# Kernel optimization log

Measured on AMD Instinct MI355X. Metric: run time of the kernel, lower is better.

The kernel has to match this reference:

```python
"""Two layers of a hybrid decoder trunk with parallel head groups (Hymba-style).

Each layer applies sandwich-normalised sub-layers:
  x = x + RMSNorm_post(W_out [mLSTM | sliding-window GQA with sinks | differential attention](RMSNorm_pre(x) W_in))
  x = x + RMSNorm_post(squared-ReLU MLP(RMSNorm_pre(x)))
One combined input projection W_in supplies the columns of all three head groups.
Every mixer is causal.

Input  x: (BATCH, SEQ, D_MODEL) float32
Output  : (BATCH, SEQ, D_MODEL)
"""
import math
import jax, jax.numpy as jnp
from jax import lax

D_MODEL = 1024
BATCH = 8
SEQ = 8192
DEPTH = 2

HEAD_DIM = 64
M_HEADS = 4
M_DIM = 64
CONV_WIDTH = 4
CHUNK = 128
S_HEADS = 8
S_KV_HEADS = 2
WINDOW = 128
D_HEADS = 4
D_QK = 32
D_V = 64
Q_BLOCK = 128
ROPE_THETA = 10000.0
D_FF = 4 * D_MODEL
EPS = 1e-6

M_WIDTH = M_HEADS * M_DIM
S_WIDTH = S_HEADS * HEAD_DIM
S_KV_WIDTH = S_KV_HEADS * HEAD_DIM
D_QK_WIDTH = D_HEADS * 2 * D_QK
D_WIDTH = D_HEADS * D_V
MIX_WIDTH = M_WIDTH + S_WIDTH + D_WIDTH
SPLIT_SIZES = (M_WIDTH, M_WIDTH, M_WIDTH, M_WIDTH, M_HEADS, M_HEADS,
               S_WIDTH, S_KV_WIDTH, S_KV_WIDTH,
               D_QK_WIDTH, D_QK_WIDTH, D_WIDTH)
IN_WIDTH = sum(SPLIT_SIZES)


def rms_norm(x, g):
    xf = x.astype(jnp.float32)
    y = xf * lax.rsqrt(jnp.mean(xf * xf, axis=-1, keepdims=True) + EPS)
    return (y * g.astype(jnp.float32)).astype(x.dtype)


def rope(x, pos):
    d = x.shape[-1]
    half = d // 2
    inv = ROPE_THETA ** (-jnp.arange(half, dtype=jnp.float32) * 2.0 / d)
    ang = pos.astype(jnp.float32)[:, None] * inv[None, :]
    cos = jnp.cos(ang)[None, :, None, :]
    sin = jnp.sin(ang)[None, :, None, :]
    xf = x.astype(jnp.float32)
    x1, x2 = xf[..., :half], xf[..., half:]
    return jnp.concatenate([x1 * cos - x2 * sin, x2 * cos + x1 * sin], axis=-1).astype(x.dtype)


def split_columns(z):
    parts = []
    start = 0
    for size in SPLIT_SIZES:
        parts.append(z[..., start:start + size])
        start += size
    return parts


def causal_conv(x, w, b):
    K = w.shape[0]
    S = x.shape[1]
    xp = jnp.pad(x, ((0, 0), (K - 1, 0), (0, 0)))
    y = xp[:, 0:S, :] * w[0]
    for j in range(1, K):
        y = y + xp[:, j:j + S, :] * w[j]
    return y + b


def mlstm_chunkwise(q, k, v, i_pre, f_pre):
    """Stabilised mLSTM, chunkwise-parallel. q,k,v: (B,S,H,D); i_pre,f_pre: (B,S,H).
    C_t = f_t C_{t-1} + i_t v_t k_t^T, n_t = f_t n_{t-1} + i_t k_t,
    h~_t = C_t q_t / max(|n_t . q_t|, 1), i_t = exp(i_pre), f_t = sigmoid(f_pre).
    Returns h~: (B,S,H,D) float32."""
    B, S, H, D = q.shape
    L = CHUNK
    nC = S // L
    qf = q.astype(jnp.float32)
    kf = k.astype(jnp.float32) * (D ** -0.5)
    vf = v.astype(jnp.float32)
    logf = jax.nn.log_sigmoid(f_pre.astype(jnp.float32))
    ig = i_pre.astype(jnp.float32)

    def to_chunks(a):
        a = a.reshape((B, nC, L, H) + a.shape[3:])
        return jnp.moveaxis(a, (1, 3), (0, 2))

    causal = jnp.tril(jnp.ones((L, L), dtype=bool))

    def step(carry, xs):
        C, n, m = carry
        qc, kc, vc, ic, fc = xs
        b = jnp.cumsum(fc, axis=-1)
        dmat = b[..., :, None] - b[..., None, :] + ic[..., None, :]
        dmat = jnp.where(causal, dmat, -jnp.inf)
        inter = b + m[..., None]
        m_t = jnp.maximum(inter, jnp.max(dmat, axis=-1))
        w_intra = jnp.exp(dmat - m_t[..., None])
        sc = jnp.einsum('bhtd,bhsd->bhts', qc, kc) * w_intra
        a_inter = jnp.exp(inter - m_t)
        num = (a_inter[..., None] * jnp.einsum('bhvk,bhtk->bhtv', C, qc)
               + jnp.einsum('bhts,bhsv->bhtv', sc, vc))
        den = a_inter * jnp.einsum('bhk,bhtk->bht', n, qc) + jnp.sum(sc, axis=-1)
        h = num / jnp.maximum(jnp.abs(den), jnp.exp(-m_t))[..., None]
        b_last = b[..., -1]
        g = b_last[..., None] - b + ic
        m_new = jnp.maximum(b_last + m, jnp.max(g, axis=-1))
        w_state = jnp.exp(g - m_new[..., None])
        decay = jnp.exp(b_last + m - m_new)
        C_new = decay[..., None, None] * C + jnp.einsum('bhs,bhsv,bhsk->bhvk', w_state, vc, kc)
        n_new = decay[..., None] * n + jnp.einsum('bhs,bhsk->bhk', w_state, kc)
        return (C_new, n_new, m_new), h

    init = (jnp.zeros((B, H, D, D), jnp.float32),
            jnp.zeros((B, H, D), jnp.float32),
            jnp.zeros((B, H), jnp.float32))
    xs = (to_chunks(qf), to_chunks(kf), to_chunks(vf), to_chunks(ig), to_chunks(logf))
    _, h = lax.scan(step, init, xs)
    return jnp.moveaxis(h, (0, 2), (1, 3)).reshape(B, S, H, D)


def sliding_window_gqa(q, k, v, sinks):
    """Causal sliding-window GQA with per-head sink logits, banded blocks of WINDOW queries.
    q: (B,S,Hq,D), k,v: (B,S,Hkv,D), sinks: (Hq,). Key j visible to query t iff 0 <= t-j < WINDOW."""
    B, S, Hq, D = q.shape
    Hkv = k.shape[2]
    G = Hq // Hkv
    W = WINDOW
    nB = S // W
    qb = q.reshape(B, nB, W, Hkv, G, D)

    def band(a):
        ab = a.reshape(B, nB, W, Hkv, D)
        prev = jnp.pad(ab, ((0, 0), (1, 0), (0, 0), (0, 0), (0, 0)))[:, :-1]
        return jnp.concatenate([prev, ab], axis=2)

    kb, vb = band(k), band(v)
    s = jnp.einsum('bnqhgd,bnkhd->bnhgqk', qb, kb).astype(jnp.float32) * (D ** -0.5)
    qpos = jnp.arange(W)[:, None] + W
    kpos = jnp.arange(2 * W)[None, :]
    rel = qpos - kpos
    valid = (rel >= 0) & (rel < W)
    valid = valid[None] & ((jnp.arange(nB)[:, None, None] > 0) | (kpos[None] >= W))
    s = jnp.where(valid[None, :, None, None], s, -jnp.inf)
    sink = sinks.astype(jnp.float32).reshape(Hkv, G)[None, None, :, :, None]
    mx = jnp.maximum(jnp.max(s, axis=-1), sink)
    e = jnp.exp(s - mx[..., None])
    denom = jnp.sum(e, axis=-1) + jnp.exp(sink - mx)
    p = e / denom[..., None]
    o = jnp.einsum('bnhgqk,bnkhd->bnqhgd', p.astype(v.dtype), vb)
    return o.reshape(B, S, Hq, D)


def differential_attention(q, k, v, lam):
    """Causal differential attention over 128-query blocks.
    q,k: (B,S,H,2,Dqk), v: (B,S,H,Dv), lam: scalar. out = (softmax(q1k1) - lam softmax(q2k2)) v."""
    B, S, H, _, Dk = q.shape
    nQ = S // Q_BLOCK
    qb = jnp.moveaxis(q.reshape(B, nQ, Q_BLOCK, H, 2, Dk), 1, 0)
    kpos = jnp.arange(S)

    def block(args):
        qblk, i = args
        s = jnp.einsum('bqhmd,bkhmd->bhmqk', qblk, k).astype(jnp.float32) * (Dk ** -0.5)
        qpos = i * Q_BLOCK + jnp.arange(Q_BLOCK)
        s = jnp.where(kpos[None, :] <= qpos[:, None], s, -jnp.inf)
        p = jax.nn.softmax(s, axis=-1)
        a = p[:, :, 0] - lam * p[:, :, 1]
        return jnp.einsum('bhqk,bkhd->bqhd', a.astype(v.dtype), v)

    o = lax.map(block, (qb, jnp.arange(nQ)))
    return jnp.moveaxis(o, 0, 1).reshape(B, S, H, v.shape[-1])


def hybrid_layer(x, layer_idx, w_in, conv_w, conv_b, i_bias, f_bias, m_norm_g, sinks,
                 lam_q1, lam_k1, lam_q2, lam_k2, sub_g, w_out, w_up, w_down,
                 g_pre_mix, g_post_mix, g_pre_mlp, g_post_mlp):
    B, S, _ = x.shape
    pos = jnp.arange(S)
    h = rms_norm(x, g_pre_mix)
    z = h @ w_in
    mq, mk, mv, mo, mi, mf, sq, sk, sv, dq, dk, dv = split_columns(z)

    qk = jax.nn.silu(causal_conv(jnp.concatenate([mq, mk], axis=-1), conv_w, conv_b))
    m_q = qk[..., :M_WIDTH].reshape(B, S, M_HEADS, M_DIM)
    m_k = qk[..., M_WIDTH:].reshape(B, S, M_HEADS, M_DIM)
    m_v = mv.reshape(B, S, M_HEADS, M_DIM)
    h_m = mlstm_chunkwise(m_q, m_k, m_v, mi + i_bias, mf + f_bias)
    h_m = rms_norm(h_m, m_norm_g.reshape(M_HEADS, M_DIM)).reshape(B, S, M_WIDTH)
    out_m = (jax.nn.sigmoid(mo.astype(jnp.float32)) * h_m).astype(x.dtype)

    s_q = rope(sq.reshape(B, S, S_HEADS, HEAD_DIM), pos)
    s_k = rope(sk.reshape(B, S, S_KV_HEADS, HEAD_DIM), pos)
    s_v = sv.reshape(B, S, S_KV_HEADS, HEAD_DIM)
    out_s = sliding_window_gqa(s_q, s_k, s_v, sinks).reshape(B, S, S_WIDTH)

    d_q = rope(dq.reshape(B, S, D_HEADS * 2, D_QK), pos).reshape(B, S, D_HEADS, 2, D_QK)
    d_k = rope(dk.reshape(B, S, D_HEADS * 2, D_QK), pos).reshape(B, S, D_HEADS, 2, D_QK)
    d_v = dv.reshape(B, S, D_HEADS, D_V)
    lam_init = 0.8 - 0.6 * math.exp(-0.3 * layer_idx)
    lam = (jnp.exp(jnp.sum(lam_q1.astype(jnp.float32) * lam_k1.astype(jnp.float32)))
           - jnp.exp(jnp.sum(lam_q2.astype(jnp.float32) * lam_k2.astype(jnp.float32)))
           + lam_init)
    o_d = differential_attention(d_q, d_k, d_v, lam)
    out_d = (rms_norm(o_d, sub_g) * (1.0 - lam_init)).reshape(B, S, D_WIDTH).astype(x.dtype)

    mix = jnp.concatenate([out_m, out_s.astype(x.dtype), out_d], axis=-1) @ w_out
    x = x + rms_norm(mix, g_post_mix)

    h2 = rms_norm(x, g_pre_mlp)
    u = jnp.square(jax.nn.relu(h2 @ w_up))
    x = x + rms_norm(u @ w_down, g_post_mlp)
    return x


def setup_inputs(seed: int = 0) -> dict:
    key = jax.random.key(seed)
    ks = jax.random.split(key, 21)
    f32 = jnp.float32

    def nrm(k, shape, scale):
        return jax.random.normal(k, shape, f32) * scale

    def gain(k, shape):
        return 1.0 + 0.02 * jax.random.normal(k, shape, f32)

    return {
        'x': jax.random.normal(ks[0], (BATCH, SEQ, D_MODEL), f32),
        'w_in': nrm(ks[1], (DEPTH, D_MODEL, IN_WIDTH), D_MODEL ** -0.5),
        'conv_w': nrm(ks[2], (DEPTH, CONV_WIDTH, 2 * M_WIDTH), CONV_WIDTH ** -0.5),
        'conv_b': nrm(ks[3], (DEPTH, 2 * M_WIDTH), 0.01),
        'i_bias': nrm(ks[4], (DEPTH, M_HEADS), 0.1),
        'f_bias': 3.0 + nrm(ks[5], (DEPTH, M_HEADS), 0.5),
        'm_norm_g': gain(ks[6], (DEPTH, M_WIDTH)),
        'sinks': nrm(ks[7], (DEPTH, S_HEADS), 0.5),
        'lam_q1': nrm(ks[8], (DEPTH, D_QK), 0.1),
        'lam_k1': nrm(ks[9], (DEPTH, D_QK), 0.1),
        'lam_q2': nrm(ks[10], (DEPTH, D_QK), 0.1),
        'lam_k2': nrm(ks[11], (DEPTH, D_QK), 0.1),
        'sub_g': gain(ks[12], (DEPTH, D_V)),
        'w_out': nrm(ks[13], (DEPTH, MIX_WIDTH, D_MODEL), MIX_WIDTH ** -0.5),
        'w_up': nrm(ks[14], (DEPTH, D_MODEL, D_FF), D_MODEL ** -0.5),
        'w_down': nrm(ks[15], (DEPTH, D_FF, D_MODEL), D_FF ** -0.5),
        'g_pre_mix': gain(ks[16], (DEPTH, D_MODEL)),
        'g_post_mix': gain(ks[17], (DEPTH, D_MODEL)),
        'g_pre_mlp': gain(ks[18], (DEPTH, D_MODEL)),
        'g_post_mlp': gain(ks[19], (DEPTH, D_MODEL)),
    }


def reference(x, w_in, conv_w, conv_b, i_bias, f_bias, m_norm_g, sinks,
              lam_q1, lam_k1, lam_q2, lam_k2, sub_g, w_out, w_up, w_down,
              g_pre_mix, g_post_mix, g_pre_mlp, g_post_mlp):
    for l in range(DEPTH):
        x = hybrid_layer(x, l, w_in[l], conv_w[l], conv_b[l], i_bias[l], f_bias[l],
                         m_norm_g[l], sinks[l], lam_q1[l], lam_k1[l], lam_q2[l], lam_k2[l],
                         sub_g[l], w_out[l], w_up[l], w_down[l],
                         g_pre_mix[l], g_post_mix[l], g_pre_mlp[l], g_post_mlp[l])
    return x
```

## Files before the change

### kernel.hip

```cpp
#include <hip/hip_runtime.h>
#include <hip/hip_cooperative_groups.h>
#include <cstdio>
#include <cstdint>
namespace cg = cooperative_groups;

#ifndef PH_MASK
#define PH_MASK 0x3ff
#endif
#ifndef REP_MASK
#define REP_MASK 0
#endif
#ifndef ONE_LAUNCH
#define ONE_LAUNCH 1
#endif

#define LAS __attribute__((address_space(3)))
typedef unsigned short bf16_t;
typedef short bf16x8 __attribute__((ext_vector_type(8)));
typedef short s16x4 __attribute__((ext_vector_type(4)));
typedef float f32x4 __attribute__((ext_vector_type(4)));
typedef float f32x2 __attribute__((ext_vector_type(2)));
typedef float f32x16 __attribute__((ext_vector_type(16)));
typedef unsigned u32x4 __attribute__((ext_vector_type(4)));
typedef unsigned u32x2 __attribute__((ext_vector_type(2)));
typedef __bf16 bf16x2_t __attribute__((ext_vector_type(2)));
typedef LAS unsigned char* lds_t;

constexpr int BATCH = 8, SEQ = 8192, DM = 1024, FF = 4096, NTOK = BATCH * SEQ;
constexpr int INW = 2568, ZP = 2816;
constexpr int ZC_MQ = 0, ZC_MK = 256, ZC_MV = 512, ZC_MO = 768, ZC_SQ = 1024, ZC_SK = 1536, ZC_SV = 1664, ZC_DQ = 1792, ZC_DK = 2048, ZC_DV = 2304, ZC_G = 2560;
constexpr float EPS = 1e-6f;
constexpr int NWAVES = 8, NTHREADS = 512;

constexpr size_t MiB = 1u << 20;
constexpr size_t WS_W = 2 * MiB;
constexpr size_t W_LAYER = 24 * MiB, W_IN = 0, W_OUT = 6 * MiB, W_UP = 8 * MiB, W_DOWN = 16 * MiB;
constexpr size_t WS_ROPE = 50 * MiB;
constexpr size_t WS_RS = 52 * MiB;
constexpr size_t WS_XB = 54 * MiB;
constexpr size_t WS_MIX = 182 * MiB;
constexpr size_t WS_U = 310 * MiB;
constexpr size_t WS_ZB = 310 * MiB;
constexpr size_t WS_CAT = 662 * MiB;
constexpr size_t WS_DC = 822 * MiB;
constexpr size_t WS_DN = 854 * MiB;
constexpr size_t WS_DEC = 855 * MiB;
constexpr size_t WS_CS = 856 * MiB;
constexpr size_t WS_NS = 872 * MiB;
constexpr size_t WS_END = 874 * MiB;

constexpr int LDS_BYTES = 147456;

struct Params {
    const float* in[20];
    float* out;
    unsigned char* ws;
    int ph_lo, ph_hi;
};

__device__ __forceinline__ unsigned pk2(float lo, float hi) { f32x2 v = {lo, hi}; bf16x2_t b = __builtin_convertvector(v, bf16x2_t); return __builtin_bit_cast(unsigned, b); }
__device__ __forceinline__ bf16_t f2bf(float f) { return (bf16_t)(pk2(f, 0.f) & 0xffffu); }
__device__ __forceinline__ float bf2f(unsigned u16) { return __uint_as_float(u16 << 16); }
__device__ __forceinline__ float bflo(unsigned w) { return __uint_as_float(w << 16); }
__device__ __forceinline__ float bfhi(unsigned w) { return __uint_as_float(w & 0xffff0000u); }
__device__ __forceinline__ int crow(int i, int h) { return (i & 3) + 8 * (i >> 2) + 4 * h; }
__device__ __forceinline__ float wave_sum(float v) {
#pragma unroll
    for (int o = 1; o < 64; o <<= 1) v += __shfl_xor(v, o);
    return v;
}
__device__ __forceinline__ float swap_add(float v) { auto rr = __builtin_amdgcn_permlane32_swap(__float_as_uint(v), __float_as_uint(v), false, false); return __uint_as_float(rr[0]) + __uint_as_float(rr[1]); }
__device__ __forceinline__ float swap_max(float v) { auto rr = __builtin_amdgcn_permlane32_swap(__float_as_uint(v), __float_as_uint(v), false, false); return fmaxf(__uint_as_float(rr[0]), __uint_as_float(rr[1])); }
#define MFMA32(a, b, c) __builtin_amdgcn_mfma_f32_32x32x16_bf16((a), (b), (c), 0, 0, 0)
__device__ __forceinline__ bf16x8 pack8(const f32x16& x, int s) {
    u32x4 p; p.x = pk2(x[8 * s], x[8 * s + 1]); p.y = pk2(x[8 * s + 2], x[8 * s + 3]); p.z = pk2(x[8 * s + 4], x[8 * s + 5]); p.w = pk2(x[8 * s + 6], x[8 * s + 7]);
    return __builtin_bit_cast(bf16x8, p);
}
__device__ __forceinline__ bf16x8 lds16(lds_t p) { return *(const LAS bf16x8*)p; }
__device__ __forceinline__ bf16x8 lds8x2(lds_t p0, lds_t p1) { s16x4 a = *(const LAS s16x4*)p0, b = *(const LAS s16x4*)p1; return __builtin_shufflevector(a, b, 0, 1, 2, 3, 4, 5, 6, 7); }
__device__ __forceinline__ float sigmoidf_(float x) { return 1.f / (1.f + __expf(-x)); }
__device__ __forceinline__ float logsigmoidf_(float x) { return fminf(x, 0.f) - log1pf(__expf(-fabsf(x))); }

__device__ __forceinline__ int otid() { int t = threadIdx.x; asm volatile("" : "+v"(t)); return t; }
template <class T> __device__ __forceinline__ T* optr(T* p) { asm volatile("" : "+s"(p)); return p; }
namespace pg8 {
constexpr int BM = 256, BK = 64, HALF = 128, HTB = HALF * BK * 2, STAGE_BYTES = 8 * HTB, NXCD = 8, WGM = 8;
__host__ __device__ __forceinline__ int lds_byte(int r, int c) { const int st = (r >> 4) * 2 + (c >> 5), rr = r & 15, cc = c & 31, ob = rr * 64 + cc * 2; return st * 1024 + (ob ^ (((ob >> 9) & 1) << 5)); }
__host__ __device__ __forceinline__ void stage_rc(int b, int& R, int& C) { const int st = b / 1024, sb = b % 1024, swz = sb ^ (((sb >> 9) & 1) << 5); R = (st >> 1) * 16 + swz / 64; C = (st & 1) * 32 + (swz % 64) / 2; }
__host__ __device__ __forceinline__ int perm32(int rho) { const int n = rho >> 4, i = rho & 15; return 8 * (i >> 2) + 4 * n + (i & 3); }
struct Unit { int pm, pn; };
struct Gemm { const bf16_t* A; const bf16_t* Bt; int M, N, K; };
struct StaticOrder {
    int nM, nN, nwg, G, c;
    __host__ __device__ void init(int M, int N, int G_, int c_) { nM = M / BM; nN = N / BM; nwg = nM * nN; G = G_; c = c_; }
    __host__ __device__ bool next(int i, Unit& u) const {
        const long L = (long)i * G + c; if (L >= nwg) return false;
        int wgid = (int)L; { const int q = nwg / NXCD, r = nwg % NXCD, xcd = wgid % NXCD, off = wgid / NXCD; wgid = (xcd < r ? xcd * (q + 1) : r * (q + 1) + (xcd - r) * q) + off; }
        const int nig = WGM * nN, gid = wgid / nig, fm = gid * WGM, gsz = (nM - fm) < WGM ? (nM - fm) : WGM;
        u.pm = fm + ((wgid % nig) % gsz); u.pn = (wgid % nig) / gsz; return true;
    }
    __device__ __forceinline__ void a_ready(const Unit&) const {}
    __device__ __forceinline__ void done(const Unit&) const {}
};

template <int ACT> struct EpiRow {
    static constexpr bool PERM = true, AFTER_DRAIN = false;
    bf16_t* O; int ldc; const float* rs;
    __device__ __forceinline__ void operator()(const f32x4 (&acc)[2][2][4][2], const Unit& u, int wr, int wc, int fr, int fq) const {
        const int row0 = u.pm * BM + wr * 64 + fr, col0 = u.pn * BM + wc * 32 + 8 * fq;
#pragma unroll
        for (int ai = 0; ai < 2; ++ai)
#pragma unroll
            for (int m = 0; m < 4; ++m) { const int row = row0 + ai * HALF + m * 16; const float s = rs ? rs[row] : 1.f; bf16_t* rowp = O + (size_t)row * ldc + col0;
#pragma unroll
                for (int bj = 0; bj < 2; ++bj) { f32x4 v0 = acc[ai][bj][m][0] * s, v1 = acc[ai][bj][m][1] * s;
                    if (ACT == 1) {
#pragma unroll
                        for (int i = 0; i < 4; ++i) { const float a = fmaxf(v0[i], 0.f), b = fmaxf(v1[i], 0.f); v0[i] = a * a; v1[i] = b * b; } }
                    u32x4 w; w.x = pk2(v0[0], v0[1]); w.y = pk2(v0[2], v0[3]); w.z = pk2(v1[0], v1[1]); w.w = pk2(v1[2], v1[3]);
                    *(u32x4*)(rowp + bj * HALF) = w; } }
    }
};
struct EpiInProj {
    static constexpr bool PERM = true, AFTER_DRAIN = false;
    bf16_t* O; const float* rs; const f32x2* rope;
    __device__ __forceinline__ void operator()(const f32x4 (&acc)[2][2][4][2], const Unit& u, int wr, int wc, int fr, int fq) const {
        const int row0 = u.pm * BM + wr * 64 + fr, col0 = u.pn * BM + wc * 32 + 8 * fq;
        const int pn = u.pn;
        const int j64 = 4 * (wc & 1) + fq;
#pragma unroll
        for (int ai = 0; ai < 2; ++ai)
#pragma unroll
            for (int m = 0; m < 4; ++m) { const int row = row0 + ai * HALF + m * 16; const float s = rs[row]; bf16_t* rowp = O + (size_t)row * ZP + col0;
                const f32x2* tb = rope + (size_t)(row & (SEQ - 1)) * 32;
#pragma unroll
                for (int bj = 0; bj < 2; ++bj) { f32x4 v0 = acc[ai][bj][m][0] * s, v1 = acc[ai][bj][m][1] * s;
                    const bool r64 = (pn == 4) || (pn == 5) || (pn == 6 && bj == 0), r32 = (pn == 7) || (pn == 8);
                    if (r64 || r32) {
                        f32x2 cs[4];
                        if (r64) { const f32x4 t0 = *(const f32x4*)(tb + 4 * j64), t1 = *(const f32x4*)(tb + 4 * j64 + 2); cs[0] = (f32x2){t0[0], t0[1]}; cs[1] = (f32x2){t0[2], t0[3]}; cs[2] = (f32x2){t1[0], t1[1]}; cs[3] = (f32x2){t1[2], t1[3]}; }
                        else {
#pragma unroll
                            for (int i = 0; i < 4; ++i) cs[i] = tb[8 * fq + 2 * i]; }
#pragma unroll
                        for (int i = 0; i < 4; ++i) { const float a = v0[i], b = v1[i]; v0[i] = a * cs[i].x - b * cs[i].y; v1[i] = b * cs[i].x + a * cs[i].y; }
                    }
                    u32x4 w; w.x = pk2(v0[0], v0[1]); w.y = pk2(v0[2], v0[3]); w.z = pk2(v1[0], v1[1]); w.w = pk2(v1[2], v1[3]);
                    *(u32x4*)(rowp + bj * HALF) = w; } }
    }
};

template <class Epi, class Sched, bool ALIGN_EPI = false, bool SP2 = false>
__device__ __forceinline__ void gemm_phase(lds_t lds, const Gemm g, const Sched& S, const Epi& E) {
    const int tid = otid(), wid = __builtin_amdgcn_readfirstlane(tid >> 6), lane = tid & 63, wr = wid >> 2, wc = wid & 3, fr = lane & 15, fq = lane >> 4;
    const int K = g.K, nt = K / BK;
    unsigned voffA[2], voffB[2];
#pragma unroll
    for (int i = 0; i < 2; ++i) { int R, C; stage_rc(tid * 16 + i * 8192, R, C); const int Rb = Epi::PERM ? ((R & ~31) + perm32(R & 31)) : R;
        voffA[i] = (unsigned)(R * K + C) * 2u; voffB[i] = (unsigned)(Rb * K + C) * 2u; }
    const size_t kstep = (size_t)(BK * 2);
    const size_t hstep = (size_t)HALF * K * 2;
    const size_t tstep = 2 * hstep;
    const unsigned ldsw = (unsigned)wid * 1024u;
    const int aoff = lds_byte(wr * 64 + fr, fq * 8), boff = lds_byte(wc * 32 + fr, fq * 8);
#define PG8_SA(b, h) (((b) * 2 + (h)) * HTB)
#define PG8_SB(b, h) ((4 + (b) * 2 + (h)) * HTB)
#define PG8_STAGE(bufoff, gbase, voff) do { _Pragma("unroll") for (int _i = 0; _i < 2; ++_i) \
        __builtin_amdgcn_global_load_lds((const unsigned*)((const char*)(gbase) + (voff)[_i]), (LAS unsigned*)(lds + (bufoff) + ldsw + _i * 8192), 16, 0, 0); } while (0)
#define PG8_LDA(dst, b, h) do { _Pragma("unroll") for (int m = 0; m < 4; ++m) _Pragma("unroll") for (int k = 0; k < 2; ++k) dst[m][k] = *(const LAS bf16x8*)(lds + PG8_SA(b, h) + aoff + m * 2048 + k * 1024); } while (0)
#define PG8_LDB(dst, b, h) do { _Pragma("unroll") for (int n = 0; n < 2; ++n) _Pragma("unroll") for (int k = 0; k < 2; ++k) dst[n][k] = *(const LAS bf16x8*)(lds + PG8_SB(b, h) + boff + n * 2048 + k * 1024); } while (0)
#define PG8_MMA(ai, bj, At, Bt) do { __builtin_amdgcn_s_setprio(1); _Pragma("unroll") for (int m = 0; m < 4; ++m) _Pragma("unroll") for (int n = 0; n < 2; ++n) _Pragma("unroll") for (int k = 0; k < 2; ++k) \
        acc[ai][bj][m][n] = __builtin_amdgcn_mfma_f32_16x16x32_bf16(Bt[n][k], At[m][k], acc[ai][bj][m][n], 0, 0, 0); __builtin_amdgcn_s_setprio(0); } while (0)
#define PG8_WAIT_V(n) asm volatile("s_waitcnt vmcnt(" #n ")" ::: "memory")
#define PG8_WAIT_L(n) asm volatile("s_waitcnt lgkmcnt(" #n ")" ::: "memory")
#define PG8_BAR __builtin_amdgcn_s_barrier()
#define PG8_SCHED __builtin_amdgcn_sched_barrier(0)
    Unit cur, nxt; int ui = 0;
    if (!S.next(0, cur)) return;
    f32x4 acc[2][2][4][2];
#pragma unroll
    for (int a = 0; a < 2; ++a)
#pragma unroll
        for (int b = 0; b < 2; ++b)
#pragma unroll
            for (int m = 0; m < 4; ++m)
#pragma unroll
                for (int n = 0; n < 2; ++n) acc[a][b][m][n] = (f32x4){0.f, 0.f, 0.f, 0.f};
    bf16x8 At[4][2], B0[2][2], B1[2][2];
    const char* cA = (const char*)g.A + (size_t)cur.pm * tstep; const char* cB = (const char*)g.Bt + (size_t)cur.pn * tstep;
    S.a_ready(cur);
    if constexpr (SP2) {
        PG8_STAGE(PG8_SB(0, 0), cB, voffB); PG8_STAGE(PG8_SB(0, 1), cB + hstep, voffB); PG8_STAGE(PG8_SA(0, 0), cA, voffA); PG8_STAGE(PG8_SA(0, 1), cA + hstep, voffA);
        if (wr == 1) PG8_BAR;
        PG8_WAIT_V(2); PG8_BAR;
        PG8_STAGE(PG8_SB(1, 0), cB + kstep, voffB); PG8_STAGE(PG8_SA(1, 0), cA + kstep, voffA); PG8_STAGE(PG8_SB(1, 1), cB + hstep + kstep, voffB);
        PG8_WAIT_V(6); PG8_BAR;
    } else {
        PG8_STAGE(PG8_SB(0, 0), cB, voffB); PG8_STAGE(PG8_SA(0, 0), cA, voffA); PG8_STAGE(PG8_SB(0, 1), cB + hstep, voffB); PG8_STAGE(PG8_SA(0, 1), cA + hstep, voffA);
        if (wr == 1) PG8_BAR;
        PG8_WAIT_V(4); PG8_BAR;
        PG8_STAGE(PG8_SB(1, 0), cB + kstep, voffB); PG8_STAGE(PG8_SA(1, 0), cA + kstep, voffA); PG8_STAGE(PG8_SB(1, 1), cB + hstep + kstep, voffB);
        PG8_WAIT_V(6); PG8_BAR;
    }
    for (;;) {
        const bool has_next = S.next(ui + 1, nxt);
        const char* nA = has_next ? (const char*)g.A + (size_t)nxt.pm * tstep : cA; const char* nB = has_next ? (const char*)g.Bt + (size_t)nxt.pn * tstep : cB;
        for (int t = 0; t < nt; t += 2) {
            const bool last = (t == nt - 2);
            const char* a1 = cA + (size_t)(t + 1) * kstep;
            const char* a2 = last ? nA : cA + (size_t)(t + 2) * kstep; const char* b2 = last ? nB : cB + (size_t)(t + 2) * kstep;
            const char* a3 = a2 + kstep; const char* b3 = b2 + kstep;
            if (last && has_next) S.a_ready(nxt);
            if constexpr (SP2) {
            PG8_LDB(B0, 0, 0); PG8_LDB(B1, 0, 1); PG8_SCHED; PG8_LDA(At, 0, 0); PG8_STAGE(PG8_SA(1, 1), a1 + hstep, voffA);
            PG8_WAIT_V(8); PG8_WAIT_L(0); PG8_BAR; PG8_MMA(0, 0, At, B0); PG8_MMA(0, 1, At, B1); PG8_BAR; PG8_SCHED;
            PG8_LDA(At, 0, 1); PG8_STAGE(PG8_SB(0, 0), b2, voffB); PG8_STAGE(PG8_SB(0, 1), b2 + hstep, voffB); PG8_STAGE(PG8_SA(0, 0), a2, voffA);
            PG8_WAIT_V(8); PG8_WAIT_L(0); PG8_BAR; PG8_MMA(1, 0, At, B0); PG8_MMA(1, 1, At, B1); PG8_BAR; PG8_SCHED;
            PG8_LDB(B0, 1, 0); PG8_LDB(B1, 1, 1); PG8_SCHED; PG8_LDA(At, 1, 0); PG8_STAGE(PG8_SA(0, 1), a2 + hstep, voffA);
            PG8_WAIT_V(8); PG8_WAIT_L(0); PG8_BAR; PG8_MMA(0, 0, At, B0); PG8_MMA(0, 1, At, B1); PG8_BAR; PG8_SCHED;
            PG8_LDA(At, 1, 1); PG8_STAGE(PG8_SB(1, 0), b3, voffB); PG8_STAGE(PG8_SB(1, 1), b3 + hstep, voffB); PG8_STAGE(PG8_SA(1, 0), a3, voffA);
            PG8_WAIT_V(8); PG8_WAIT_L(0); PG8_BAR; PG8_MMA(1, 0, At, B0); PG8_MMA(1, 1, At, B1); PG8_BAR; PG8_SCHED;
            } else {
            PG8_LDB(B0, 0, 0); PG8_SCHED; PG8_LDA(At, 0, 0); PG8_STAGE(PG8_SA(1, 1), a1 + hstep, voffA);
            PG8_WAIT_L(8); PG8_BAR; PG8_WAIT_L(0); PG8_MMA(0, 0, At, B0); PG8_BAR; PG8_SCHED;
            PG8_LDB(B1, 0, 1); PG8_STAGE(PG8_SB(0, 0), b2, voffB);
            PG8_BAR; PG8_WAIT_L(0); PG8_MMA(0, 1, At, B1); PG8_BAR;
            PG8_LDA(At, 0, 1); PG8_STAGE(PG8_SA(0, 0), a2, voffA);
            PG8_BAR; PG8_WAIT_L(0); PG8_MMA(1, 0, At, B0); PG8_BAR; PG8_SCHED;
// ... 318 lines not shown
        const u32x4 ow = *(const u32x4*)(Z + (t0 + t) * ZP + ZC_MO + hh * 64 + 8 * ch);
        const f32x4 g0 = *(const f32x4*)(mg + 8 * ch), g1 = *(const f32x4*)(mg + 8 * ch + 4);
        u32x4 o;
        o.x = pk2(bflo(hw.x) * g0[0] * sigmoidf_(bflo(ow.x)), bfhi(hw.x) * g0[1] * sigmoidf_(bfhi(ow.x)));
        o.y = pk2(bflo(hw.y) * g0[2] * sigmoidf_(bflo(ow.y)), bfhi(hw.y) * g0[3] * sigmoidf_(bfhi(ow.y)));
        o.z = pk2(bflo(hw.z) * g1[0] * sigmoidf_(bflo(ow.z)), bfhi(hw.z) * g1[1] * sigmoidf_(bfhi(ow.z)));
        o.w = pk2(bflo(hw.w) * g1[2] * sigmoidf_(bflo(ow.w)), bfhi(hw.w) * g1[3] * sigmoidf_(bfhi(ow.w)));
        *(u32x4*)(CAT + (t0 + t) * DM + hh * 64 + 8 * ch) = o;
    }
    __syncthreads();
}

constexpr int TS256 = 520;
__device__ __forceinline__ void swa_item(const Params& P, int l, int item, lds_t lds) {
    const int tid = otid(), lane = tid & 63, w = tid >> 6, r = lane & 31, h = lane >> 5; unsigned char* const ws_ = optr(P.ws);
    const int kvh = item & 1, nb = (item >> 1) & 63, b = item >> 7;
    const size_t t0 = (size_t)b * SEQ + (size_t)nb * 128;
    const bf16_t* Z = (const bf16_t*)(ws_ + WS_ZB);
    lds_t Ks = lds, VT = lds + 256 * RS64, Os = VT + 64 * TS256;
#pragma unroll
    for (int q = 0; q < 4; ++q) {
        const int e = tid + q * 512, kb = e >> 3, ch = e & 7;
        u32x4 kw = {0u, 0u, 0u, 0u}, vw = {0u, 0u, 0u, 0u};
        if (nb > 0 || kb >= 128) { const bf16_t* zr = Z + (t0 - 128 + kb) * ZP; kw = *(const u32x4*)(zr + ZC_SK + kvh * 64 + 8 * ch); vw = *(const u32x4*)(zr + ZC_SV + kvh * 64 + 8 * ch); }
        *(LAS u32x4*)(Ks + kb * RS64 + ch * 16) = kw;
        const unsigned vv[4] = {vw.x, vw.y, vw.z, vw.w};
#pragma unroll
        for (int i = 0; i < 4; ++i) { *(LAS bf16_t*)(VT + (8 * ch + 2 * i) * TS256 + kb * 2) = (bf16_t)(vv[i] & 0xffffu); *(LAS bf16_t*)(VT + (8 * ch + 2 * i + 1) * TS256 + kb * 2) = (bf16_t)(vv[i] >> 16); }
    }
    __syncthreads();
    bf16_t* CAT = (bf16_t*)(ws_ + WS_CAT);
    lds_t Ow = Os + w * 32 * RS64;
    for (int cc = w; cc < 16; cc += 8) {
        const int hq = cc >> 2, qt = cc & 3, hg = kvh * 4 + hq, ql = 32 * qt + r;
        const float sink = P.in[7][l * 8 + hg];
        const bf16_t* qp = Z + (t0 + ql) * ZP + ZC_SQ + hg * 64;
        bf16x8 qf[4];
#pragma unroll
        for (int ks = 0; ks < 4; ++ks) qf[ks] = *(const bf16x8*)(qp + 16 * ks + 8 * h);
        f32x16 S[5];
        float mx = sink;
#pragma unroll
        for (int k5 = 0; k5 < 5; ++k5) {
            const int kt = qt + k5;
            S[k5] = (f32x16){};
#pragma unroll
            for (int ks = 0; ks < 4; ++ks) S[k5] = MFMA32(lds16(Ks + (32 * kt + r) * RS64 + (16 * ks + 8 * h) * 2), qf[ks], S[k5]);
#pragma unroll
            for (int i = 0; i < 16; ++i) { const int kb = 32 * kt + crow(i, h); const bool ok = (kb > ql) && (kb <= ql + 128) && (nb > 0 || kb >= 128);
                S[k5][i] = ok ? S[k5][i] * 0.125f : -1e30f; mx = fmaxf(mx, S[k5][i]); }
        }
        mx = swap_max(mx);
        float sum = 0.f;
#pragma unroll
        for (int k5 = 0; k5 < 5; ++k5)
#pragma unroll
            for (int i = 0; i < 16; ++i) { S[k5][i] = __expf(S[k5][i] - mx); sum += S[k5][i]; }
        sum = swap_add(sum) + __expf(sink - mx);
        const float inv = 1.f / sum;
        f32x16 O[2] = {};
#pragma unroll
        for (int k5 = 0; k5 < 5; ++k5) {
            const int kt = qt + k5;
#pragma unroll
            for (int i = 0; i < 16; ++i) S[k5][i] *= inv;
#pragma unroll
            for (int s2 = 0; s2 < 2; ++s2) { const bf16x8 pf = pack8(S[k5], s2);
#pragma unroll
                for (int dt = 0; dt < 2; ++dt) { lds_t vp = VT + (32 * dt + r) * TS256 + (32 * kt + 16 * s2 + 4 * h) * 2; O[dt] = MFMA32(lds8x2(vp, vp + 16), pf, O[dt]); } }
        }
#pragma unroll
        for (int dt = 0; dt < 2; ++dt)
#pragma unroll
            for (int i = 0; i < 16; ++i) *(LAS bf16_t*)(Ow + r * RS64 + (32 * dt + crow(i, h)) * 2) = f2bf(O[dt][i]);
        asm volatile("s_waitcnt lgkmcnt(0)" ::: "memory");
#pragma unroll
        for (int it = 0; it < 4; ++it) { const int row = it * 8 + (lane >> 3), ch = lane & 7; const u32x4 v = *(const LAS u32x4*)(Ow + row * RS64 + ch * 16);
            *(u32x4*)(CAT + (t0 + 32 * qt + row) * DM + 256 + hg * 64 + 8 * ch) = v; }
        asm volatile("s_waitcnt lgkmcnt(0)" ::: "memory");
    }
    __syncthreads();
}

constexpr int DK_BYTES = 64 * RS64;
constexpr int TS64 = 136;
constexpr int DV_BYTES = 64 * TS64;
constexpr int DBUF = DK_BYTES + DV_BYTES;
__device__ __forceinline__ void diff_item(const Params& P, int l, int seq, int qb, lds_t lds, float lam, float oscale) {
    const int tid = otid(), lane = tid & 63, w = tid >> 6, r = lane & 31, h = lane >> 5; unsigned char* const ws_ = optr(P.ws);
    const int b = seq >> 2, hd = seq & 3;
    const size_t row0 = (size_t)b * SEQ;
    const bf16_t* Z = (const bf16_t*)(ws_ + WS_ZB);
    const int qrow = qb * 256 + w * 32 + r, wmin = qb * 256 + w * 32;
    const bf16_t* qp = Z + (row0 + qrow) * ZP + ZC_DQ + hd * 64;
    bf16x8 qf[2][2];
#pragma unroll
    for (int m = 0; m < 2; ++m)
#pragma unroll
        for (int ks = 0; ks < 2; ++ks) qf[m][ks] = *(const bf16x8*)(qp + 32 * m + 16 * ks + 8 * h);
    f32x16 O[2][2] = {};
    float mx[2] = {-1e30f, -1e30f}, ls[2] = {0.f, 0.f};
    const int NT = 4 * qb + 4;
    constexpr float C = 0.17677669529663687f * 1.4426950408889634f;
    const int skey = tid >> 3, sch = tid & 7;
    const bf16_t* kg = Z + (row0 + skey) * ZP + ZC_DK + hd * 64 + 8 * sch; const bf16_t* vg = Z + (row0 + skey) * ZP + ZC_DV + hd * 64 + 8 * sch;
    lds_t Os = lds + 2 * DBUF;
    u32x4 kreg = *(const u32x4*)kg, vreg = *(const u32x4*)vg;
    auto stage_write = [&](int buf) {
        lds_t Kb = lds + buf * DBUF, Vb = Kb + DK_BYTES;
        *(LAS u32x4*)(Kb + skey * RS64 + sch * 16) = kreg;
        const unsigned vv[4] = {vreg.x, vreg.y, vreg.z, vreg.w};
#pragma unroll
        for (int i = 0; i < 4; ++i) { *(LAS bf16_t*)(Vb + (8 * sch + 2 * i) * TS64 + skey * 2) = (bf16_t)(vv[i] & 0xffffu); *(LAS bf16_t*)(Vb + (8 * sch + 2 * i + 1) * TS64 + skey * 2) = (bf16_t)(vv[i] >> 16); }
    };
    stage_write(0);
    __syncthreads();
    for (int kt = 0; kt < NT; ++kt) {
        if (kt + 1 < NT) { kreg = *(const u32x4*)(kg + (size_t)(kt + 1) * 64 * ZP); vreg = *(const u32x4*)(vg + (size_t)(kt + 1) * 64 * ZP); }
        if (64 * kt <= wmin + 31) {
            lds_t Kb = lds + (kt & 1) * DBUF, Vb = Kb + DK_BYTES;
            const bool needmask = (64 * kt + 63 > wmin);
            f32x16 S[2][2];
#pragma unroll
            for (int m = 0; m < 2; ++m)
#pragma unroll
                for (int kh = 0; kh < 2; ++kh) { S[m][kh] = (f32x16){};
#pragma unroll
                    for (int ks = 0; ks < 2; ++ks) S[m][kh] = MFMA32(lds16(Kb + (32 * kh + r) * RS64 + (32 * m + 16 * ks + 8 * h) * 2), qf[m][ks], S[m][kh]); }
            if (needmask) {
#pragma unroll
                for (int kh = 0; kh < 2; ++kh)
#pragma unroll
                    for (int i = 0; i < 16; ++i) { const int key = 64 * kt + 32 * kh + crow(i, h); if (key > qrow) { S[0][kh][i] = -1e30f; S[1][kh][i] = -1e30f; } }
            }
            bf16x8 pf[2][2][2];
#pragma unroll
            for (int m = 0; m < 2; ++m) {
                float tm = S[m][0][0];
#pragma unroll
                for (int kh = 0; kh < 2; ++kh)
#pragma unroll
                    for (int i = 0; i < 16; ++i) tm = fmaxf(tm, S[m][kh][i]);
                const float mnew = fmaxf(mx[m], swap_max(tm));
                if (__any(mnew > mx[m])) {
                    const float alpha = __builtin_amdgcn_exp2f((mx[m] - mnew) * C);
                    ls[m] *= alpha;
#pragma unroll
                    for (int dt = 0; dt < 2; ++dt)
#pragma unroll
                        for (int i = 0; i < 16; ++i) O[m][dt][i] *= alpha;
                    mx[m] = mnew;
                }
                const float nb = -mx[m] * C;
                float sum = 0.f;
#pragma unroll
                for (int kh = 0; kh < 2; ++kh)
#pragma unroll
                    for (int i = 0; i < 16; ++i) { const float p = __builtin_amdgcn_exp2f(fmaf(S[m][kh][i], C, nb)); S[m][kh][i] = p; sum += p; }
                ls[m] += sum;
#pragma unroll
                for (int kh = 0; kh < 2; ++kh)
#pragma unroll
                    for (int s2 = 0; s2 < 2; ++s2) pf[m][kh][s2] = pack8(S[m][kh], s2);
            }
#pragma unroll
            for (int dt = 0; dt < 2; ++dt)
#pragma unroll
                for (int kh = 0; kh < 2; ++kh)
#pragma unroll
                    for (int s2 = 0; s2 < 2; ++s2) { lds_t vp = Vb + (32 * dt + r) * TS64 + (32 * kh + 16 * s2 + 4 * h) * 2; const bf16x8 vf = lds8x2(vp, vp + 16);
                        O[0][dt] = MFMA32(vf, pf[0][kh][s2], O[0][dt]); O[1][dt] = MFMA32(vf, pf[1][kh][s2], O[1][dt]); }
        }
        if (kt + 1 < NT) stage_write((kt + 1) & 1);
        __syncthreads();
    }
    const float i1 = 1.f / swap_add(ls[0]), i2 = lam / swap_add(ls[1]);
    float ss = 0.f;
#pragma unroll
    for (int dt = 0; dt < 2; ++dt)
#pragma unroll
        for (int i = 0; i < 16; ++i) { const float o = O[0][dt][i] * i1 - O[1][dt][i] * i2; O[0][dt][i] = o; ss += o * o; }
    ss = swap_add(ss);
    const float rn = oscale / sqrtf(ss * (1.f / 64.f) + EPS);
    lds_t Ow = Os + w * 32 * RS64;
#pragma unroll
    for (int dt = 0; dt < 2; ++dt)
#pragma unroll
        for (int i = 0; i < 16; ++i) *(LAS bf16_t*)(Ow + r * RS64 + (32 * dt + crow(i, h)) * 2) = f2bf(O[0][dt][i] * rn);
    asm volatile("s_waitcnt lgkmcnt(0)" ::: "memory");
    bf16_t* CAT = (bf16_t*)(ws_ + WS_CAT);
    const float* sg = P.in[12] + l * 64;
#pragma unroll
    for (int it = 0; it < 4; ++it) { const int row = it * 8 + (lane >> 3), ch = lane & 7; const u32x4 v = *(const LAS u32x4*)(Ow + row * RS64 + ch * 16);
        const f32x4 g0 = *(const f32x4*)(sg + 8 * ch), g1 = *(const f32x4*)(sg + 8 * ch + 4);
        u32x4 o; o.x = pk2(bflo(v.x) * g0[0], bfhi(v.x) * g0[1]); o.y = pk2(bflo(v.y) * g0[2], bfhi(v.y) * g0[3]); o.z = pk2(bflo(v.z) * g1[0], bfhi(v.z) * g1[1]); o.w = pk2(bflo(v.w) * g1[2], bfhi(v.w) * g1[3]);
        *(u32x4*)(CAT + (row0 + wmin + row) * DM + 768 + hd * 64 + 8 * ch) = o; }
    __syncthreads();
}

constexpr int N_PHASES = 19;
__global__ void __launch_bounds__(NTHREADS, 2) hybrid_fwd(Params P) {
    extern __shared__ __attribute__((aligned(16))) unsigned char lds_raw[];
    lds_t lds = (lds_t)lds_raw;
    cg::grid_group grid = cg::this_grid();
    const int G = gridDim.x, lo = P.ph_lo, hi = P.ph_hi;
    int ph = 0;
#define PHASE_BEGIN(k) if (((PH_MASK >> (k)) & 1) && lo <= ph && ph < hi) { for (int rep_ = 0; rep_ <= ((REP_MASK >> (k)) & 1); ++rep_) { if (rep_) grid.sync();
#define PHASE_END   } if (ph + 1 < hi) grid.sync(); } ++ph;
    PHASE_BEGIN(0) prologue(P, lds, G); PHASE_END
    for (int l = 0; l < 2; ++l) {
        unsigned char* wb = P.ws + WS_W + (size_t)l * W_LAYER;
        bf16_t* XB = (bf16_t*)(P.ws + WS_XB); float* RS = (float*)(P.ws + WS_RS);
        PHASE_BEGIN(1) {
            pg8::Gemm g{XB, (const bf16_t*)(wb + W_IN), NTOK, ZP, DM}; pg8::StaticOrder S; S.init(NTOK, ZP, G, (int)blockIdx.x);
            pg8::EpiInProj E{(bf16_t*)(P.ws + WS_ZB), RS, (const f32x2*)(P.ws + WS_ROPE)};
            pg8::gemm_phase<pg8::EpiInProj, pg8::StaticOrder, true, true>(lds, g, S, E);
        } PHASE_END
        PHASE_BEGIN(2) {
            for (int it = blockIdx.x; it < 2048; it += G) mlstm_a_item(P, l, it, lds);
            for (int it = blockIdx.x; it < 1024; it += G) swa_item(P, l, it, lds);
        } PHASE_END
        PHASE_BEGIN(3) {
            mlstm_scan(P, G);
            float d1 = 0.f, d2 = 0.f;
            for (int i = 0; i < 32; ++i) { d1 += P.in[8][l * 32 + i] * P.in[9][l * 32 + i]; d2 += P.in[10][l * 32 + i] * P.in[11][l * 32 + i]; }
            const float lam_init = 0.8f - 0.6f * expf(-0.3f * (float)l);
            const float lam = expf(d1) - expf(d2) + lam_init;
            for (int vg = blockIdx.x; vg < 256; vg += G) {
                const int seq = vg >> 3, j = vg & 7;
                diff_item(P, l, seq, 31 - j, lds, lam, 1.f - lam_init);
                diff_item(P, l, seq, 16 + j, lds, lam, 1.f - lam_init);
                diff_item(P, l, seq, 15 - j, lds, lam, 1.f - lam_init);
                diff_item(P, l, seq, j, lds, lam, 1.f - lam_init);
            }
        } PHASE_END
        PHASE_BEGIN(4) {
            for (int it = blockIdx.x; it < 2048; it += G) mlstm_c_item(P, l, it, lds);
        } PHASE_END
        PHASE_BEGIN(5) {
            pg8::Gemm g{(const bf16_t*)(P.ws + WS_CAT), (const bf16_t*)(wb + W_OUT), NTOK, DM, DM}; pg8::StaticOrder S; S.init(NTOK, DM, G, (int)blockIdx.x);
            pg8::EpiRow<0> E{(bf16_t*)(P.ws + WS_MIX), DM, nullptr};
            pg8::gemm_phase<pg8::EpiRow<0>, pg8::StaticOrder, true, true>(lds, g, S, E);
        } PHASE_END
        PHASE_BEGIN(6) resid_pass(P, P.in[17] + l * DM, false, G); PHASE_END
        PHASE_BEGIN(7) {
            pg8::Gemm g{XB, (const bf16_t*)(wb + W_UP), NTOK, FF, DM}; pg8::StaticOrder S; S.init(NTOK, FF, G, (int)blockIdx.x);
            pg8::EpiRow<1> E{(bf16_t*)(P.ws + WS_U), FF, RS};
            pg8::gemm_phase<pg8::EpiRow<1>, pg8::StaticOrder, true, true>(lds, g, S, E);
        } PHASE_END
        PHASE_BEGIN(8) {
            pg8::Gemm g{(const bf16_t*)(P.ws + WS_U), (const bf16_t*)(wb + W_DOWN), NTOK, DM, FF}; pg8::StaticOrder S; S.init(NTOK, DM, G, (int)blockIdx.x);
            pg8::EpiRow<0> E{(bf16_t*)(P.ws + WS_MIX), DM, nullptr};
            pg8::gemm_phase<pg8::EpiRow<0>, pg8::StaticOrder, true, true>(lds, g, S, E);
        } PHASE_END
        PHASE_BEGIN(9) resid_pass(P, P.in[19] + l * DM, l == 1, G); PHASE_END
    }
// ... 32 lines not shown
```

Before: 5.871 ms.

## Prescale diff-attn Q in epilogue, use transposed LDS reads for V, lazy max rescale

```diff
diff --git a/kernel.hip b/kernel.hip
--- a/kernel.hip
+++ b/kernel.hip
@@ -30,6 +30,7 @@
 constexpr int INW = 2568, ZP = 2816;
 constexpr int ZC_MQ = 0, ZC_MK = 256, ZC_MV = 512, ZC_MO = 768, ZC_SQ = 1024, ZC_SK = 1536, ZC_SV = 1664, ZC_DQ = 1792, ZC_DK = 2048, ZC_DV = 2304, ZC_G = 2560;
 constexpr float EPS = 1e-6f;
+constexpr float DQ_SCALE = 0.17677669529663687f * 1.4426950408889634f;
 constexpr int NWAVES = 8, NTHREADS = 512;
 
 constexpr size_t MiB = 1u << 20;
@@ -144,6 +145,7 @@
                             for (int i = 0; i < 4; ++i) cs[i] = tb[8 * fq + 2 * i]; }
 #pragma unroll
                         for (int i = 0; i < 4; ++i) { const float a = v0[i], b = v1[i]; v0[i] = a * cs[i].x - b * cs[i].y; v1[i] = b * cs[i].x + a * cs[i].y; }
+                        if (pn == 7) { v0 = v0 * DQ_SCALE; v1 = v1 * DQ_SCALE; }
                     }
                     u32x4 w; w.x = pk2(v0[0], v0[1]); w.y = pk2(v0[2], v0[3]); w.z = pk2(v1[0], v1[1]); w.w = pk2(v1[2], v1[3]);
                     *(u32x4*)(rowp + bj * HALF) = w; } }
@@ -628,10 +630,10 @@
     __syncthreads();
 }
 
-constexpr int DK_BYTES = 64 * RS64;
-constexpr int TS64 = 136;
-constexpr int DV_BYTES = 64 * TS64;
-constexpr int DBUF = DK_BYTES + DV_BYTES;
+typedef short v4i16_t __attribute__((ext_vector_type(4)));
+__device__ __forceinline__ s16x4 vtr(lds_t p) { return __builtin_bit_cast(s16x4, __builtin_amdgcn_ds_read_tr16_b64_v4i16((LAS v4i16_t*)p)); }
+constexpr int DKS = 144, DVS = 192;
+constexpr int DK_BYTES = 64 * DKS, DV_BYTES = 64 * DVS, DBUF = DK_BYTES + DV_BYTES;
 __device__ __forceinline__ void diff_item(const Params& P, int l, int seq, int qb, lds_t lds, float lam, float oscale) {
     const int tid = otid(), lane = tid & 63, w = tid >> 6, r = lane & 31, h = lane >> 5; unsigned char* const ws_ = optr(P.ws);
     const int b = seq >> 2, hd = seq & 3;
@@ -645,79 +647,60 @@
 #pragma unroll
         for (int ks = 0; ks < 2; ++ks) qf[m][ks] = *(const bf16x8*)(qp + 32 * m + 16 * ks + 8 * h);
     f32x16 O[2][2] = {};
-    float mx[2] = {-1e30f, -1e30f}, ls[2] = {0.f, 0.f};
+    f32x16 negm[2] = {};
+    float mx[2] = {0.f, 0.f}, ls[2] = {0.f, 0.f};
     const int NT = 4 * qb + 4;
-    constexpr float C = 0.17677669529663687f * 1.4426950408889634f;
     const int skey = tid >> 3, sch = tid & 7;
     const bf16_t* kg = Z + (row0 + skey) * ZP + ZC_DK + hd * 64 + 8 * sch; const bf16_t* vg = Z + (row0 + skey) * ZP + ZC_DV + hd * 64 + 8 * sch;
     lds_t Os = lds + 2 * DBUF;
     u32x4 kreg = *(const u32x4*)kg, vreg = *(const u32x4*)vg;
-    auto stage_write = [&](int buf) {
-        lds_t Kb = lds + buf * DBUF, Vb = Kb + DK_BYTES;
-        *(LAS u32x4*)(Kb + skey * RS64 + sch * 16) = kreg;
-        const unsigned vv[4] = {vreg.x, vreg.y, vreg.z, vreg.w};
-#pragma unroll
-        for (int i = 0; i < 4; ++i) { *(LAS bf16_t*)(Vb + (8 * sch + 2 * i) * TS64 + skey * 2) = (bf16_t)(vv[i] & 0xffffu); *(LAS bf16_t*)(Vb + (8 * sch + 2 * i + 1) * TS64 + skey * 2) = (bf16_t)(vv[i] >> 16); }
-    };
-    stage_write(0);
+    const int soffk = skey * DKS + sch * 16, soffv = DK_BYTES + skey * DVS + sch * 16;
+    const int koff = r * DKS + 16 * h, voff = DK_BYTES + (((lane & 15) >> 2) + 4 * h) * DVS + (16 * ((lane >> 4) & 1) + 4 * (lane & 3)) * 2;
+    *(LAS u32x4*)(lds + soffk) = kreg; *(LAS u32x4*)(lds + soffv) = vreg;
     __syncthreads();
     for (int kt = 0; kt < NT; ++kt) {
         if (kt + 1 < NT) { kreg = *(const u32x4*)(kg + (size_t)(kt + 1) * 64 * ZP); vreg = *(const u32x4*)(vg + (size_t)(kt + 1) * 64 * ZP); }
         if (64 * kt <= wmin + 31) {
-            lds_t Kb = lds + (kt & 1) * DBUF, Vb = Kb + DK_BYTES;
+            lds_t Tb = lds + (kt & 1) * DBUF;
             const bool needmask = (64 * kt + 63 > wmin);
-            f32x16 S[2][2];
-#pragma unroll
-            for (int m = 0; m < 2; ++m)
-#pragma unroll
-                for (int kh = 0; kh < 2; ++kh) { S[m][kh] = (f32x16){};
-#pragma unroll
-                    for (int ks = 0; ks < 2; ++ks) S[m][kh] = MFMA32(lds16(Kb + (32 * kh + r) * RS64 + (32 * m + 16 * ks + 8 * h) * 2), qf[m][ks], S[m][kh]); }
-            if (needmask) {
+            bf16x8 pf[2][2][2];
+#pragma unroll
+            for (int m = 0; m < 2; ++m) {
+                f32x16 S0 = negm[m], S1 = negm[m];
+#pragma unroll
+                for (int ks = 0; ks < 2; ++ks) { S0 = MFMA32(lds16(Tb + koff + (32 * m + 16 * ks) * 2), qf[m][ks], S0); S1 = MFMA32(lds16(Tb + koff + 32 * DKS + (32 * m + 16 * ks) * 2), qf[m][ks], S1); }
+                if (needmask) {
+#pragma unroll
+                    for (int i = 0; i < 16; ++i) { const int key = 64 * kt + crow(i, h); if (key > qrow) S0[i] = -1e30f; if (key + 32 > qrow) S1[i] = -1e30f; }
+                }
+                float ta = fmaxf(fmaxf(S0[0], S0[1]), S1[0]), tb = fmaxf(fmaxf(S0[2], S0[3]), S1[1]); ta = fmaxf(fmaxf(ta, S1[2]), S1[3]);
+#pragma unroll
+                for (int i = 4; i < 16; i += 4) { ta = fmaxf(fmaxf(ta, S0[i]), S0[i + 1]); tb = fmaxf(fmaxf(tb, S0[i + 2]), S0[i + 3]); ta = fmaxf(fmaxf(ta, S1[i]), S1[i + 1]); tb = fmaxf(fmaxf(tb, S1[i + 2]), S1[i + 3]); }
+                const float tm = swap_max(fmaxf(ta, tb));
+                if (kt == 0 || __any(tm > 8.f)) {
+                    const float dl = (kt == 0) ? tm : fmaxf(tm, 0.f);
+                    mx[m] += dl;
+                    const float alpha = (kt == 0) ? 1.f : __builtin_amdgcn_exp2f(-dl);
+                    ls[m] *= alpha;
+#pragma unroll
+                    for (int i = 0; i < 16; ++i) { S0[i] -= dl; S1[i] -= dl; O[m][0][i] *= alpha; O[m][1][i] *= alpha; negm[m][i] = -mx[m]; }
+                }
+                float sa = 0.f, sb = 0.f;
+#pragma unroll
+                for (int i = 0; i < 16; ++i) { S0[i] = __builtin_amdgcn_exp2f(S0[i]); S1[i] = __builtin_amdgcn_exp2f(S1[i]); sa += S0[i]; sb += S1[i]; }
+                ls[m] += sa + sb;
+                pf[m][0][0] = pack8(S0, 0); pf[m][0][1] = pack8(S0, 1); pf[m][1][0] = pack8(S1, 0); pf[m][1][1] = pack8(S1, 1);
+            }
+#pragma unroll
+            for (int dt = 0; dt < 2; ++dt)
 #pragma unroll
                 for (int kh = 0; kh < 2; ++kh)
 #pragma unroll
-                    for (int i = 0; i < 16; ++i) { const int key = 64 * kt + 32 * kh + crow(i, h); if (key > qrow) { S[0][kh][i] = -1e30f; S[1][kh][i] = -1e30f; } }
-            }
-            bf16x8 pf[2][2][2];
-#pragma unroll
-            for (int m = 0; m < 2; ++m) {
-                float tm = S[m][0][0];
-#pragma unroll
-                for (int kh = 0; kh < 2; ++kh)
-#pragma unroll
-                    for (int i = 0; i < 16; ++i) tm = fmaxf(tm, S[m][kh][i]);
-                const float mnew = fmaxf(mx[m], swap_max(tm));
-                if (__any(mnew > mx[m])) {
-                    const float alpha = __builtin_amdgcn_exp2f((mx[m] - mnew) * C);
-                    ls[m] *= alpha;
-#pragma unroll
-                    for (int dt = 0; dt < 2; ++dt)
-#pragma unroll
-                        for (int i = 0; i < 16; ++i) O[m][dt][i] *= alpha;
-                    mx[m] = mnew;
-                }
-                const float nb = -mx[m] * C;
-                float sum = 0.f;
-#pragma unroll
-                for (int kh = 0; kh < 2; ++kh)
-#pragma unroll
-                    for (int i = 0; i < 16; ++i) { const float p = __builtin_amdgcn_exp2f(fmaf(S[m][kh][i], C, nb)); S[m][kh][i] = p; sum += p; }
-                ls[m] += sum;
-#pragma unroll
-                for (int kh = 0; kh < 2; ++kh)
-#pragma unroll
-                    for (int s2 = 0; s2 < 2; ++s2) pf[m][kh][s2] = pack8(S[m][kh], s2);
-            }
-#pragma unroll
-            for (int dt = 0; dt < 2; ++dt)
-#pragma unroll
-                for (int kh = 0; kh < 2; ++kh)
-#pragma unroll
-                    for (int s2 = 0; s2 < 2; ++s2) { lds_t vp = Vb + (32 * dt + r) * TS64 + (32 * kh + 16 * s2 + 4 * h) * 2; const bf16x8 vf = lds8x2(vp, vp + 16);
+                    for (int s2 = 0; s2 < 2; ++s2) { lds_t vp = Tb + voff + (32 * kh + 16 * s2) * DVS + 64 * dt; const s16x4 lo = vtr(vp), hi = vtr(vp + 8 * DVS);
+                        const bf16x8 vf = __builtin_shufflevector(lo, hi, 0, 1, 2, 3, 4, 5, 6, 7);
                         O[0][dt] = MFMA32(vf, pf[0][kh][s2], O[0][dt]); O[1][dt] = MFMA32(vf, pf[1][kh][s2], O[1][dt]); }
         }
-        if (kt + 1 < NT) stage_write((kt + 1) & 1);
+        if (kt + 1 < NT) { lds_t Nb = lds + ((kt + 1) & 1) * DBUF; *(LAS u32x4*)(Nb + soffk) = kreg; *(LAS u32x4*)(Nb + soffv) = vreg; }
         __syncthreads();
     }
     const float i1 = 1.f / swap_add(ls[0]), i2 = lam / swap_add(ls[1]);
```

After: 5.702 ms. -2.9%, faster.
